# Kernel tuning notes

Hardware: AMD Instinct MI355X
Metric: run time of the kernel (lower is better)

Reference implementation:

```python
import math
import jax, jax.numpy as jnp
from jax import lax
import numpy as np

D_MODEL = 1024
BATCH = 16
SEQ = 4096
DEPTH = 1

HEAD_DIM = 64
NSA_HEADS = 8
NSA_KV_HEADS = 2
NSA_GROUP = NSA_HEADS // NSA_KV_HEADS
SB_HEADS = 8
CMP_BLOCK = 32
CMP_STRIDE = 16
CMP_HIDDEN = HEAD_DIM
SEL_BLOCK = 64
SEL_TOPK = 16
WINDOW = 512
NSA_QBLOCK = 64
SB_QBLOCK = 128
N_BUCKETS = 32
MAX_DISTANCE = 128
D_FF = 4 * D_MODEL
EPS = 1e-6
FORCED_BONUS = 1e4
NEG_BLOCK = -1e9
NEG_LOGIT = -1e30

Q_A_W = NSA_HEADS * HEAD_DIM
KV_A_W = NSA_KV_HEADS * HEAD_DIM
GATE_A_W = NSA_HEADS * 3
SB_W = SB_HEADS * HEAD_DIM
IN_SPLITS = (Q_A_W, KV_A_W, KV_A_W, KV_A_W, KV_A_W, KV_A_W, KV_A_W, GATE_A_W, SB_W, SB_W, SB_W, D_MODEL, D_MODEL)
IN_WIDTH = Q_A_W + 6 * KV_A_W + GATE_A_W + 3 * SB_W + 2 * D_MODEL


def rms_norm(x, g):
    x32 = x.astype(jnp.float32)
    y = x32 * lax.rsqrt(jnp.mean(x32 * x32, axis=-1, keepdims=True) + EPS)
    return (y * g.astype(jnp.float32)).astype(x.dtype)


def rel_bucket(dist):
    n = jnp.maximum(dist, 0)
    max_exact = N_BUCKETS // 2
    nf = jnp.maximum(n, 1).astype(jnp.float32)
    large = max_exact + (jnp.log(nf / max_exact) / math.log(MAX_DISTANCE / max_exact) * (N_BUCKETS - max_exact)).astype(jnp.int32)
    large = jnp.minimum(large, N_BUCKETS - 1)
    return jnp.where(n < max_exact, n, large)


def masked_softmax(logits, mask):
    masked = jnp.where(mask, logits, NEG_LOGIT)
    m = jnp.max(masked, axis=-1, keepdims=True)
    e = jnp.where(mask, jnp.exp(masked - m), 0.0)
    return e / jnp.maximum(jnp.sum(e, axis=-1, keepdims=True), 1e-30)


def compress_blocks(src, pos, w1, w2):
    B, S = src.shape[0], src.shape[1]
    nc = (S - CMP_BLOCK) // CMP_STRIDE + 1
    idx = jnp.arange(nc)[:, None] * CMP_STRIDE + jnp.arange(CMP_BLOCK)[None, :]
    blk = src[:, idx] + pos[None, None, :, None, :]
    blk = blk.transpose(0, 1, 3, 2, 4).reshape(B, nc, NSA_KV_HEADS, CMP_BLOCK * HEAD_DIM)
    return jax.nn.silu(blk @ w1) @ w2


def cmp_to_sel_overlap(nc, nsel):
    c_start = jnp.arange(nc) * CMP_STRIDE
    s_start = jnp.arange(nsel) * SEL_BLOCK
    ov = jnp.minimum(c_start[:, None] + CMP_BLOCK, s_start[None, :] + SEL_BLOCK) - jnp.maximum(c_start[:, None], s_start[None, :])
    return jnp.clip(ov, 0, CMP_BLOCK).astype(jnp.float32) / CMP_BLOCK


def nsa_attention(q, k_cmp, v_cmp, k_slc, v_slc, k_win, v_win, gates, rel_bias):
    B, S = q.shape[0], q.shape[1]
    nc = k_cmp.shape[1]
    nsel = S // SEL_BLOCK
    n_top = min(SEL_TOPK, nsel)
    scale = HEAD_DIM ** -0.5
    cmp_last = jnp.arange(nc) * CMP_STRIDE + CMP_BLOCK - 1
    overlap = cmp_to_sel_overlap(nc, nsel)
    tbl = rel_bias.astype(jnp.float32)
    tbl_g = tbl.reshape(N_BUCKETS, NSA_KV_HEADS, NSA_GROUP)
    ksel = k_slc.reshape(B, nsel, SEL_BLOCK, NSA_KV_HEADS, HEAD_DIM).transpose(0, 3, 1, 2, 4)
    vsel = v_slc.reshape(B, nsel, SEL_BLOCK, NSA_KV_HEADS, HEAD_DIM).transpose(0, 3, 1, 2, 4)
    kw_pad = jnp.pad(k_win, ((0, 0), (WINDOW, 0), (0, 0), (0, 0)))
    vw_pad = jnp.pad(v_win, ((0, 0), (WINDOW, 0), (0, 0), (0, 0)))
    bidx = jnp.arange(B)[:, None, None, None]
    hidx = jnp.arange(NSA_KV_HEADS)[None, :, None, None]
    blk = jnp.arange(nsel)
    tok_in_blk = jnp.arange(SEL_BLOCK)
    win_off = jnp.arange(WINDOW + NSA_QBLOCK)

    def head_bias(dist):
        b = tbl[rel_bucket(dist)]
        return jnp.moveaxis(b, -1, 0).reshape(NSA_KV_HEADS, NSA_GROUP, dist.shape[0], dist.shape[1])

    def block(i):
        start = i * NSA_QBLOCK
        t = start + jnp.arange(NSA_QBLOCK)
        qb = lax.dynamic_slice_in_dim(q, start, NSA_QBLOCK, axis=1)
        gb = lax.dynamic_slice_in_dim(gates, start, NSA_QBLOCK, axis=1)
        dist_c = t[:, None] - cmp_last[None, :]
        s_c = jnp.einsum('bqhgd,bchd->bhgqc', qb, k_cmp).astype(jnp.float32) * scale + head_bias(dist_c)
        p_c = masked_softmax(s_c, dist_c >= 0)
        o_c = jnp.einsum('bhgqc,bchd->bqhgd', p_c.astype(v_cmp.dtype), v_cmp)
        imp = jnp.einsum('bhgqc,cn->bhqn', p_c, overlap)
        cur = (t // SEL_BLOCK)[:, None]
        forced = (blk == 0) | (blk == cur) | (blk == cur - 1)
        imp = jnp.where(blk > cur, NEG_BLOCK, imp + jnp.where(forced, FORCED_BONUS, 0.0))
        _, top = lax.top_k(imp, n_top)
        kg = ksel[bidx, hidx, top]
        vg = vsel[bidx, hidx, top]
        tok = top[..., None] * SEL_BLOCK + tok_in_blk
        dist_s = t[:, None, None] - tok
        bias_s = jnp.moveaxis(tbl_g[rel_bucket(dist_s), hidx[..., None]], -1, 2)
        s_s = jnp.einsum('bqhgd,bhqnkd->bhgqnk', qb, kg).astype(jnp.float32) * scale + bias_s
        shp = s_s.shape
        m_s = (dist_s >= 0)[:, :, None].reshape(B, NSA_KV_HEADS, 1, NSA_QBLOCK, -1)
        p_s = masked_softmax(s_s.reshape(shp[0], shp[1], shp[2], shp[3], -1), m_s).reshape(shp)
        o_s = jnp.einsum('bhgqnk,bhqnkd->bqhgd', p_s.astype(vg.dtype), vg)
        kwb = lax.dynamic_slice_in_dim(kw_pad, start, WINDOW + NSA_QBLOCK, axis=1)
        vwb = lax.dynamic_slice_in_dim(vw_pad, start, WINDOW + NSA_QBLOCK, axis=1)
        s_pos = start - WINDOW + win_off
        dist_w = t[:, None] - s_pos[None, :]
        m_w = (dist_w >= 0) & (dist_w < WINDOW) & (s_pos >= 0)[None, :]
        s_w = jnp.einsum('bqhgd,bkhd->bhgqk', qb, kwb).astype(jnp.float32) * scale + head_bias(dist_w)
        p_w = masked_softmax(s_w, m_w)
        o_w = jnp.einsum('bhgqk,bkhd->bqhgd', p_w.astype(vwb.dtype), vwb)
        return gb[..., 0:1] * o_c + gb[..., 1:2] * o_s + gb[..., 2:3] * o_w

    out = lax.map(block, jnp.arange(S // NSA_QBLOCK))
    return jnp.swapaxes(out, 0, 1).reshape(B, S, NSA_HEADS * HEAD_DIM)


def stick_breaking_attention(q, k, v):
    B, S = q.shape[0], q.shape[1]
    scale = HEAD_DIM ** -0.5
    key_pos = jnp.arange(S)

    def block(i):
        start = i * SB_QBLOCK
        t = start + jnp.arange(SB_QBLOCK)
        qb = lax.dynamic_slice_in_dim(q, start, SB_QBLOCK, axis=1)
        z = jnp.einsum('bqhd,bshd->bhqs', qb, k).astype(jnp.float32) * scale
        mask = key_pos[None, :] < t[:, None]
        log_keep = jnp.where(mask, jax.nn.log_sigmoid(-z), 0.0)
        suffix = lax.cumsum(log_keep, axis=3, reverse=True) - log_keep
        a = jnp.where(mask, jnp.exp(jax.nn.log_sigmoid(z) + suffix), 0.0)
        return jnp.einsum('bhqs,bshd->bqhd', a.astype(v.dtype), v)

    out = lax.map(block, jnp.arange(S // SB_QBLOCK))
    return jnp.swapaxes(out, 0, 1).reshape(B, S, SB_HEADS * HEAD_DIM)


def setup_inputs(seed: int = 0) -> dict:
    key = jax.random.key(seed)
    ks = jax.random.split(key, 20)
    f32 = jnp.float32
    nrm = lambda k, shape, s: jax.random.normal(k, shape, f32) * s
    gain = lambda k, shape: 1.0 + 0.02 * jax.random.normal(k, shape, f32)
    return {
        'x': nrm(ks[0], (BATCH, SEQ, D_MODEL), 1.0),
        'c': nrm(ks[1], (BATCH, D_MODEL), 1.0),
        'rel_bias': nrm(ks[2], (N_BUCKETS, NSA_HEADS), 0.5),
        'ada_w': nrm(ks[3], (DEPTH, D_MODEL, 6 * D_MODEL), 0.5 * D_MODEL ** -0.5),
        'ada_b': nrm(ks[4], (DEPTH, 6 * D_MODEL), 0.02),
        'norm1_g': gain(ks[5], (DEPTH, D_MODEL)),
        'norm2_g': gain(ks[6], (DEPTH, D_MODEL)),
        'w_in': nrm(ks[7], (DEPTH, D_MODEL, IN_WIDTH), D_MODEL ** -0.5),
        'cmp_pos': nrm(ks[8], (DEPTH, CMP_BLOCK, HEAD_DIM), 0.5),
        'cmp_k_w1': nrm(ks[9], (DEPTH, CMP_BLOCK * HEAD_DIM, CMP_HIDDEN), (CMP_BLOCK * HEAD_DIM) ** -0.5),
        'cmp_k_w2': nrm(ks[10], (DEPTH, CMP_HIDDEN, HEAD_DIM), CMP_HIDDEN ** -0.5),
        'cmp_v_w1': nrm(ks[11], (DEPTH, CMP_BLOCK * HEAD_DIM, CMP_HIDDEN), (CMP_BLOCK * HEAD_DIM) ** -0.5),
        'cmp_v_w2': nrm(ks[12], (DEPTH, CMP_HIDDEN, HEAD_DIM), CMP_HIDDEN ** -0.5),
        'q_norm_g': gain(ks[13], (DEPTH, HEAD_DIM)),
        'k_norm_g': gain(ks[14], (DEPTH, 3, HEAD_DIM)),
        'w_up_nsa': nrm(ks[15], (DEPTH, Q_A_W, D_MODEL), Q_A_W ** -0.5),
        'w_up_sb': nrm(ks[16], (DEPTH, SB_W, D_MODEL), SB_W ** -0.5),
        'w_out': nrm(ks[17], (DEPTH, D_MODEL, D_MODEL), D_MODEL ** -0.5),
        'mlp_w1': nrm(ks[18], (DEPTH, D_MODEL, D_FF), D_MODEL ** -0.5),
        'mlp_w2': nrm(ks[19], (DEPTH, D_FF, D_MODEL), D_FF ** -0.5),
    }


def reference(x, c, rel_bias, ada_w, ada_b, norm1_g, norm2_g, w_in, cmp_pos, cmp_k_w1, cmp_k_w2, cmp_v_w1, cmp_v_w2, q_norm_g, k_norm_g, w_up_nsa, w_up_sb, w_out, mlp_w1, mlp_w2):
    B, S, _ = x.shape
    split_at = np.cumsum(IN_SPLITS)[:-1].tolist()
    kv_shape = (B, S, NSA_KV_HEADS, HEAD_DIM)
    sb_shape = (B, S, SB_HEADS, HEAD_DIM)
    h = x
    for layer in range(DEPTH):
        mod = jax.nn.silu(c) @ ada_w[layer] + ada_b[layer]
        shift1, scale1, gate1, shift2, scale2, gate2 = [m[:, None, :] for m in jnp.split(mod, 6, axis=-1)]
        u = rms_norm(h, norm1_g[layer]) * (1 + scale1) + shift1
        z = u @ w_in[layer]
        q_a, kc, vc, ksl, vsl, kwn, vwn, g_a, q_b, k_b, v_b, m_a, m_b = jnp.split(z, split_at, axis=-1)
        q_a = rms_norm(q_a.reshape(B, S, NSA_HEADS, HEAD_DIM), q_norm_g[layer]).reshape(B, S, NSA_KV_HEADS, NSA_GROUP, HEAD_DIM)
        k_cmp = rms_norm(compress_blocks(kc.reshape(kv_shape), cmp_pos[layer], cmp_k_w1[layer], cmp_k_w2[layer]), k_norm_g[layer, 0])
        v_cmp = compress_blocks(vc.reshape(kv_shape), cmp_pos[layer], cmp_v_w1[layer], cmp_v_w2[layer])
        k_slc = rms_norm(ksl.reshape(kv_shape), k_norm_g[layer, 1])
        k_win = rms_norm(kwn.reshape(kv_shape), k_norm_g[layer, 2])
        g_nsa = jax.nn.sigmoid(g_a).reshape(B, S, NSA_KV_HEADS, NSA_GROUP, 3)
        y_a = nsa_attention(q_a, k_cmp, v_cmp, k_slc, vsl.reshape(kv_shape), k_win, vwn.reshape(kv_shape), g_nsa, rel_bias) @ w_up_nsa[layer]
        y_b = stick_breaking_attention(q_b.reshape(sb_shape), k_b.reshape(sb_shape), v_b.reshape(sb_shape)) @ w_up_sb[layer]
        mixed = (jax.nn.sigmoid(m_a) * y_a + jax.nn.sigmoid(m_b) * y_b) @ w_out[layer]
        h = h + gate1 * mixed
        u2 = rms_norm(h, norm2_g[layer]) * (1 + scale2) + shift2
        ff = jnp.square(jax.nn.relu(u2 @ mlp_w1[layer])) @ mlp_w2[layer]
        h = h + gate2 * ff
    return h
```

## Files before the change

kernel.hip:

```cpp
#include <hip/hip_runtime.h>
#include <hip/hip_cooperative_groups.h>
#include <cstdio>
#include <cstdint>
namespace cg = cooperative_groups;

constexpr int NB = 16, S = 4096, DM = 1024, M = NB * S, FF = 4096;
constexpr int ZW = 4864;
constexpr int ZQ = 0, ZKC = 512, ZVC = 640, ZKS = 768, ZVS = 896, ZKW = 1024, ZVW = 1152, ZQB = 1280, ZKB = 1792, ZVB = 2304, ZMA = 2816, ZMB = 3840;
constexpr int NIN = 5120;
constexpr size_t MiB = (size_t)1 << 20;
constexpr size_t WS_WIN = 1 * MiB, WS_WUPA = 11 * MiB, WS_WUPB = 12 * MiB, WS_WOUT = 13 * MiB, WS_W1 = 15 * MiB, WS_W2 = 23 * MiB;
constexpr size_t WS_MOD = 31 * MiB, WS_PW1 = 31 * MiB + 400 * 1024, WS_CW1K = 31 * MiB + 512 * 1024, WS_CW1V = WS_CW1K + 256 * 1024;
constexpr size_t WS_KC = 32 * MiB, WS_VCT = 33 * MiB, WS_VST = 34 * MiB, WS_VWT = 50 * MiB, WS_VBT = 66 * MiB;
constexpr size_t WS_XN = 130 * MiB, WS_ATTA = 258 * MiB, WS_ATTB = 322 * MiB, WS_Z = 386 * MiB, WS_G = 994 * MiB, WS_ROWSS = 1000 * MiB, WS_SW = 1001 * MiB, WS_END = 1002 * MiB;
constexpr float LOG2E = 1.4426950408889634f, LN2 = 0.6931471805599453f;
#ifndef REP_NSA
#define REP_NSA 1
#endif
#ifndef REP_SB
#define REP_SB 1
#endif
#define REP_P0 1
#define REP_P1 1
#define REP_P3 1
// ... 806 lines not shown
        unsigned pw[16]; PACK_P(pw, s0, s1);
        pv_tile(lds + (it & 3) * STG_BYTES + 8192, pw, col, hi, oc0, oc1);
    }
    LDS_WAIT();
    unsigned long long mysel = 0ull, wsel = 0ull;
    {
        const unsigned long long curmask = (i == 63) ? ~0ull : ((1ull << (i + 1)) - 1ull);
        const int want = i + 1 < 16 ? i + 1 : 16;
        const int n = lane;
        LAS float* vbuf = (LAS float*)(lds + MISC4_OFF + 256 + wave * 256);
        for (int q = 0; q < 8; ++q) {
            float v = impw[q * 64 + n] + (n > 0 ? impw3[q * 64 + n - 1] : 0.f) + ((n == 0 || n == i || n == i - 1) ? 1.0e4f : 0.f);
            v = (n <= i) ? v : -1.0e9f;
            vbuf[n] = v;
            LDS_WAIT();
            int cgt = 0;
#pragma unroll
            for (int m4 = 0; m4 < 16; ++m4) { const f32x4 w = *(const LAS f32x4*)(vbuf + 4 * m4); cgt += (w.x > v ? 1 : 0) + (w.y > v ? 1 : 0) + (w.z > v ? 1 : 0) + (w.w > v ? 1 : 0); }
            LDS_WAIT();
            unsigned long long sel = __ballot(cgt < 16) & curmask;
            if (__builtin_popcountll(sel) != want) {
                int rank = 0;
#pragma unroll 8
                for (int mm = 0; mm < 64; ++mm) { const float vm = vbuf[mm]; rank += (vm > v || (vm == v && mm < n)) ? 1 : 0; }
                LDS_WAIT();
                sel = __ballot(rank < 16) & curmask;
            }
            if (qp == q) mysel = sel;
            wsel |= sel;
        }
    }
    LDS_WAIT();
#pragma unroll
    for (int r = 0; r < 16; ++r) { accs[r * 64] = oc0[r] * g_c; accs[(16 + r) * 64] = oc1[r] * g_c; }
    if (lane == 0) selor[wave] = wsel;
    __syncthreads();
    unsigned long long U = 0ull;
#pragma unroll
    for (int w = 0; w < 8; ++w) U |= selor[w];
    U = ((unsigned long long)__builtin_amdgcn_readfirstlane((unsigned)(U >> 32)) << 32) | (unsigned long long)__builtin_amdgcn_readfirstlane((unsigned)U);
    const v4u onesu = {0x3f803f80u, 0x3f803f80u, 0x3f803f80u, 0x3f803f80u};
    const bf16x8 ones = __builtin_bit_cast(bf16x8, onesu);
    constexpr float THR = 8.0f;
#pragma unroll 1
    for (int mode = 0; mode < 2; ++mode) {
        const bf16* Kb = Z + (size_t)b * S * ZW + (mode ? ZKW : ZKS) + hkv * 64;
        const bf16* Vb = Z + (size_t)b * S * ZW + (mode ? ZVW : ZVS) + hkv * 64;
        unsigned long long Tm;
        if (mode == 0) Tm = U;
        else { const int jlo = i >= 8 ? i - 8 : 0; const unsigned long long hm = (i == 63) ? ~0ull : ((1ull << (i + 1)) - 1ull); Tm = hm & ~((1ull << jlo) - 1ull); }
        const unsigned long long wm = mode ? Tm : wsel;
        const unsigned long long lm = mode ? Tm : mysel;
        const int dmax = mode ? 512 : 0x40000000;
        f32x16 o0, o1, os, cfar;
#pragma unroll
        for (int r = 0; r < 16; ++r) { o0[r] = 0.f; o1[r] = 0.f; os[r] = 0.f; }
        float mref = fastp ? qnorm * pmisc[mode] + pmisc[8 + head] : 0.f;
#pragma unroll
        for (int r = 0; r < 16; ++r) cfar[r] = bias_far - mref;
        const int nt = __builtin_popcountll(Tm);
        unsigned long long irem = Tm, crem = Tm;
        for (int k = 0; k < 3 && k < nt; ++k) { const int ji = msb64(irem); irem &= ~(1ull << ji); rg.issue(Kb + (size_t)ji * 64 * ZW, ZW, Vb + (size_t)ji * 64 * ZW, ZW, k); }
        if (fastp) {
        for (int it = 0; it < nt; ++it) {
            const int j = msb64(crem); crem &= ~(1ull << j);
            const int ahead = nt - 1 - it;
            RING_WAIT(ahead);
            if (it + 3 < nt) { const int ji = msb64(irem); irem &= ~(1ull << ji); rg.issue(Kb + (size_t)ji * 64 * ZW, ZW, Vb + (size_t)ji * 64 * ZW, ZW, (it + 3) & 3); }
                if ((wm >> j) & 1ull) {
                    const LAS unsigned char* stg = lds + (it & 3) * STG_BYTES;
                    const int dj = i - j;
                    const bool lsel = (lm >> j) & 1ull;
                    const int db = 64 * dj + tq - 4 * hi;
#pragma unroll
                    for (int hf = 0; hf < 2; ++hf) {
                        f32x16 s; unsigned pw[8];
                        if (dj <= 2) {
                            qk_half(stg, qf, col, hi, hf, s, -mref);
                            const LAS float* l2p = (const LAS float*)(lds + LUT2_OFF) + head * 260 + db + 5;
#pragma unroll
                            for (int r = 0; r < 16; ++r) { const float x = s[r] + l2p[63 - KKOF(hf, r)]; s[r] = (lsel && KKOF(hf, r) <= db) ? ex2(x) : 0.f; }
#pragma unroll
                            for (int r = 0; r < 8; ++r) pw[r] = pk2(s[2 * r], s[2 * r + 1]);
                        } else if (dj == 8) {
                            qk_half_c(stg, qf, col, hi, hf, s, cfar);
#pragma unroll
                            for (int r = 0; r < 16; ++r) { const int d_ = db - KKOF(hf, r); s[r] = (lsel && d_ < dmax) ? ex2(s[r]) : 0.f; }
#pragma unroll
                            for (int r = 0; r < 8; ++r) pw[r] = pk2(s[2 * r], s[2 * r + 1]);
                        } else {
                            qk_half_c(stg, qf, col, hi, hf, s, cfar);
#pragma unroll
                            for (int r = 0; r < 8; ++r) { const unsigned w_ = pk2(ex2(s[2 * r]), ex2(s[2 * r + 1])); pw[r] = lsel ? w_ : 0u; }
                        }
                        pv_half_tr(stg + 8192, pw, tra, hf, o0, o1, os, ones);
                    }
                }
        }
        } else {
        for (int it = 0; it < nt; ++it) {
            const int j = msb64(crem); crem &= ~(1ull << j);
            const int ahead = nt - 1 - it;
            RING_WAIT(ahead);
            if (it + 3 < nt) { const int ji = msb64(irem); irem &= ~(1ull << ji); rg.issue(Kb + (size_t)ji * 64 * ZW, ZW, Vb + (size_t)ji * 64 * ZW, ZW, (it + 3) & 3); }
            if ((wm >> j) & 1ull) {
                const LAS unsigned char* stg = lds + (it & 3) * STG_BYTES;
                const int dj = i - j;
                const bool nearb = dj <= 2;
                const bool lsel = (lm >> j) & 1ull;
                const int db = 64 * dj + tq - 4 * hi;
#pragma unroll
                for (int hf = 0; hf < 2; ++hf) {
                    f32x16 s;
                    float mx = NEGBIG;
                    if (nearb) {
                        qk_half(stg, qf, col, hi, hf, s, -mref);
#pragma unroll
                        for (int r = 0; r < 16; ++r) { const int d_ = db - KKOF(hf, r); const float x = s[r] + lut[min(max(d_, 0), 127)]; s[r] = (lsel && d_ >= 0) ? x : NEGBIG; mx = fmaxf(mx, s[r]); }
                    } else if (dj == 8) {
                        qk_half(stg, qf, col, hi, hf, s, bias_far - mref);
#pragma unroll
                        for (int r = 0; r < 16; ++r) { const int d_ = db - KKOF(hf, r); s[r] = (lsel && d_ < dmax) ? s[r] : NEGBIG; mx = fmaxf(mx, s[r]); }
                    } else {
                        qk_half(stg, qf, col, hi, hf, s, lsel ? bias_far - mref : NEGBIG);
#pragma unroll
                        for (int r = 0; r < 16; ++r) mx = fmaxf(mx, s[r]);
                    }
                    { auto rr_ = __builtin_amdgcn_permlane32_swap(__float_as_uint(mx), __float_as_uint(mx), false, false); mx = fmaxf(__uint_as_float(rr_[0]), __uint_as_float(rr_[1])); }
                    if (dj == 0 && hf == 0) {
                        mref = mx;
#pragma unroll
                        for (int r = 0; r < 16; ++r) s[r] -= mx;
                    } else if (__any(mx > THR)) {
                        const float dl = mx > THR ? mx : 0.f; mref += dl; const float scl = ex2(-dl);
#pragma unroll
                        for (int r = 0; r < 16; ++r) s[r] -= dl;
                        o0 = o0 * scl; o1 = o1 * scl; os = os * scl;
                    }
                    unsigned pw[8];
#pragma unroll
                    for (int r = 0; r < 8; ++r) pw[r] = pk2(ex2(s[2 * r]), ex2(s[2 * r + 1]));
                    pv_half_tr(stg + 8192, pw, tra, hf, o0, o1, os, ones);
                }
            }
        }
        }
        WAITV_BAR(0);
        l = os[0];
        const float f = (mode ? g_w : g_s) * (l > 0.f ? rcp(l) : 0.f);
        if (mode == 0) {
#pragma unroll
            for (int r = 0; r < 16; ++r) { accs[r * 64] += o0[r] * f; accs[(16 + r) * 64] += o1[r] * f; }
        } else {
            bf16* O = (bf16*)(ws + WS_ATTA) + tok * 1024 + head * 64 + 4 * hi;
#pragma unroll
            for (int r = 0; r < 16; ++r) { o0[r] = accs[r * 64] + o0[r] * f; o1[r] = accs[(16 + r) * 64] + o1[r] * f; }
#pragma unroll
            for (int k4 = 0; k4 < 4; ++k4) {
                v2u w0; w0.x = pk2(o0[4 * k4], o0[4 * k4 + 1]); w0.y = pk2(o0[4 * k4 + 2], o0[4 * k4 + 3]);
                v2u w1; w1.x = pk2(o1[4 * k4], o1[4 * k4 + 1]); w1.y = pk2(o1[4 * k4 + 2], o1[4 * k4 + 3]);
                *(v2u*)(O + 8 * k4) = w0; *(v2u*)(O + 32 + 8 * k4) = w1;
            }
        }
    }
}

template <bool MK> __device__ __forceinline__ void sb_scan(f32x16& s0, f32x16& s1, int db, int hi, float& R) {
            f32x16 k0, k1;
#pragma unroll
            for (int r = 0; r < 16; ++r) {
                const float e0 = ex2(fminf(s0[r], 80.f)), e1 = ex2(fminf(s1[r], 80.f));
                const float p0 = rcp(1.0f + e0), p1 = rcp(1.0f + e1);
                s0[r] = e0 * p0; s1[r] = e1 * p1;
                k0[r] = (!MK || KKOF(0, r) < db) ? p0 : 1.0f; k1[r] = (!MK || KKOF(1, r) < db) ? p1 : 1.0f;
            }
            float g4[8], pg[8], E[8];
#pragma unroll
            for (int k4 = 0; k4 < 4; ++k4) { g4[k4] = (k0[4 * k4] * k0[4 * k4 + 1]) * (k0[4 * k4 + 2] * k0[4 * k4 + 3]); g4[4 + k4] = (k1[4 * k4] * k1[4 * k4 + 1]) * (k1[4 * k4 + 2] * k1[4 * k4 + 3]); }
#pragma unroll
            for (int G = 0; G < 8; ++G) pg[G] = __shfl_xor(g4[G], 32);
            E[7] = 1.0f;
#pragma unroll
            for (int G = 6; G >= 0; --G) E[G] = E[G + 1] * (g4[G + 1] * pg[G + 1]);
            const float T = E[0] * (g4[0] * pg[0]);
#pragma unroll
            for (int G = 0; G < 8; ++G) {
                const float base = R * E[G] * (hi == 0 ? pg[G] : 1.0f);
                const int k4 = G & 3;
                if (G < 4) {
                    const float u3 = base, u2 = u3 * k0[4 * k4 + 3], u1 = u2 * k0[4 * k4 + 2], u0 = u1 * k0[4 * k4 + 1];
                    s0[4 * k4 + 3] = (!MK || KKOF(0, 4 * k4 + 3) < db) ? s0[4 * k4 + 3] * u3 : 0.f;
                    s0[4 * k4 + 2] = (!MK || KKOF(0, 4 * k4 + 2) < db) ? s0[4 * k4 + 2] * u2 : 0.f;
                    s0[4 * k4 + 1] = (!MK || KKOF(0, 4 * k4 + 1) < db) ? s0[4 * k4 + 1] * u1 : 0.f;
                    s0[4 * k4 + 0] = (!MK || KKOF(0, 4 * k4 + 0) < db) ? s0[4 * k4 + 0] * u0 : 0.f;
                } else {
                    const float u3 = base, u2 = u3 * k1[4 * k4 + 3], u1 = u2 * k1[4 * k4 + 2], u0 = u1 * k1[4 * k4 + 1];
                    s1[4 * k4 + 3] = (!MK || KKOF(1, 4 * k4 + 3) < db) ? s1[4 * k4 + 3] * u3 : 0.f;
                    s1[4 * k4 + 2] = (!MK || KKOF(1, 4 * k4 + 2) < db) ? s1[4 * k4 + 2] * u2 : 0.f;
                    s1[4 * k4 + 1] = (!MK || KKOF(1, 4 * k4 + 1) < db) ? s1[4 * k4 + 1] * u1 : 0.f;
                    s1[4 * k4 + 0] = (!MK || KKOF(1, 4 * k4 + 0) < db) ? s1[4 * k4 + 0] * u0 : 0.f;
                }
            }
            R *= T;
}

__device__ __forceinline__ void sb_unit(const Params& p, LAS unsigned char* lds, int b, int hp, int qb, int tid, int lane, int wave) {
    asm volatile("" : "+v"(tid)); lane = tid & 63;
    unsigned char* ws = p.ws;
    const bf16* Z = (const bf16*)(ws + WS_Z);
    const int col = lane & 31, hi = lane >> 5, w4 = wave & 3, hsel = wave >> 2, h = 2 * hp + hsel;
    const int t = 128 * qb + 32 * w4 + col;
    const size_t tok = (size_t)b * S + t;
    const int tmaxw = 128 * qb + 32 * w4 + 31;
    LAS int* flags = (LAS int*)(lds + MISC4_OFF + 128);
    Ring rg; rg.init(lds, lane, wave);
    bf16x8 qf[4];
#pragma unroll
    for (int d0 = 0; d0 < 4; ++d0) { const v4u raw = *(const v4u*)(Z + tok * ZW + ZQB + h * 64 + d0 * 16 + hi * 8);
        constexpr float QS = 0.125f * LOG2E;
        v4u sc; sc.x = pk2(bflo(raw.x) * QS, bfhi(raw.x) * QS); sc.y = pk2(bflo(raw.y) * QS, bfhi(raw.y) * QS);
        sc.z = pk2(bflo(raw.z) * QS, bfhi(raw.z) * QS); sc.w = pk2(bflo(raw.w) * QS, bfhi(raw.w) * QS);
        qf[d0] = __builtin_bit_cast(bf16x8, sc); }
    const bf16* Kb = Z + (size_t)b * S * ZW + ZKB + 2 * hp * 64;
    const bf16* Vb = Z + (size_t)b * S * ZW + ZVB + 2 * hp * 64;
    const TrAddr tra = tr_addr(lane);
    f32x16 o0, o1;
#pragma unroll
    for (int r = 0; r < 16; ++r) { o0[r] = 0.f; o1[r] = 0.f; }
    float R = 1.0f; bool dead = false;
    const int jtop = 2 * qb + 1, nt = jtop + 1;
    if (tid < 16) flags[tid] = 0;
    RING_DRAIN();
    for (int k = 0; k < 3 && k < nt; ++k) rg.issue4(Kb + (size_t)(jtop - k) * 64 * ZW, Vb + (size_t)(jtop - k) * 64 * ZW, ZW, k);
    for (int it = 0; it < nt; ++it) {
        const int j = jtop - it;
        const int ahead = nt - 1 - it;
        RING_WAIT4(ahead);
        if (it > 0) { int alld = 1;
#pragma unroll
            for (int w = 0; w < 8; ++w) alld &= flags[((it - 1) & 1) * 8 + w];
            if (alld) break; }
        if (it + 3 < nt) rg.issue4(Kb + (size_t)(j - 3) * 64 * ZW, Vb + (size_t)(j - 3) * 64 * ZW, ZW, (it + 3) & 3);
        if (!dead && 64 * j < tmaxw) {
            const LAS unsigned char* stg = lds + (it & 3) * (2 * STG_BYTES) + hsel * STG_BYTES;
            f32x16 s0, s1;
            qk_tile(stg, qf, col, hi, s0, s1, 0.f);
            const int db = t - 64 * j - 4 * hi;
            if (64 * j + 63 < tmaxw - 31) sb_scan<false>(s0, s1, db, hi, R); else sb_scan<true>(s0, s1, db, hi, R);
            unsigned pw[16]; PACK_P(pw, s0, s1);
            pv_tile_tr(stg + 8192, pw, tra, o0, o1);
            dead = __all(R < 1.0e-44f);
        }
        if (lane == 0) flags[(it & 1) * 8 + wave] = dead ? 1 : 0;
    }
    WAITV_BAR(0);
    bf16* O = (bf16*)(ws + WS_ATTA) + tok * 1024 + 512 + h * 64 + 4 * hi;
#pragma unroll
    for (int k4 = 0; k4 < 4; ++k4) {
        v2u w0; w0.x = pk2(o0[4 * k4], o0[4 * k4 + 1]); w0.y = pk2(o0[4 * k4 + 2], o0[4 * k4 + 3]);
        v2u w1; w1.x = pk2(o1[4 * k4], o1[4 * k4 + 1]); w1.y = pk2(o1[4 * k4 + 2], o1[4 * k4 + 3]);
        *(v2u*)(O + 8 * k4) = w0; *(v2u*)(O + 32 + 8 * k4) = w1;
    }
}

__device__ __forceinline__ void phase4(const Params& p, LAS unsigned char* lds, int tid, int lane, int wave) {
    for (int vb = blockIdx.x; vb < 256; vb += gridDim.x) {
    const int v = (vb & 7) * 32 + (vb >> 3);
    __syncthreads();
    { const float* rel = p.in[2]; LAS float* lut = (LAS float*)(lds + LUT_OFF);
      for (int e = tid; e < 1024; e += 512) { const int head = e >> 7, dist = e & 127;
          int bk = dist; if (dist >= 16) { bk = 16 + (int)(logf((float)dist / 16.0f) / 2.0794415416798357f * 16.0f); bk = bk < 31 ? bk : 31; }
          lut[e] = rel[bk * 8 + head] * LOG2E; } }
    __syncthreads();
    { const LAS float* lut = (const LAS float*)(lds + LUT_OFF); LAS float* l2 = (LAS float*)(lds + LUT2_OFF);
      for (int e = tid; e < 8 * 260; e += 512) { const int head = e / 260, d = e % 260 - 68; l2[e] = d < 0 ? 0.f : lut[head * 128 + (d < 127 ? d : 127)]; } }
    if (wave == 0) { const float* qg = p.in[13]; const float* kg = p.in[14]; LAS float* pm = (LAS float*)(lds + MISC4_OFF + 2304); const LAS float* lut = (const LAS float*)(lds + LUT_OFF);
        float a = fabsf(qg[lane]), b1 = fabsf(kg[64 + lane]), b2 = fabsf(kg[128 + lane]);
#pragma unroll
        for (int o = 1; o < 64; o <<= 1) { a = fmaxf(a, __shfl_xor(a, o)); b1 = fmaxf(b1, __shfl_xor(b1, o)); b2 = fmaxf(b2, __shfl_xor(b2, o)); }
        float bm = -1.0e30f, ball = 0.f;
        if (lane < 8) {
            for (int d = 0; d < 128; ++d) bm = fmaxf(bm, lut[lane * 128 + d]);
            pm[8 + lane] = bm; }
        ball = lane < 8 ? bm : -1.0e30f;
#pragma unroll
        for (int o = 1; o < 64; o <<= 1) ball = fmaxf(ball, __shfl_xor(ball, o));
        const float kn1 = 8.0f * b1 * 1.004f, kn2 = 8.0f * b2 * 1.004f, qmax = 8.0f * a * 0.125f * LOG2E * 1.004f;
        const float worst = qmax * fmaxf(kn1, kn2) + fmaxf(ball, 0.f);
        if (lane == 0) { pm[0] = kn1; pm[1] = kn2; pm[2] = (worst < 48.0f) ? 1.0f : 0.0f; } }
    __syncthreads();
        { const int pair = v >> 3, s = v & 7, b = pair >> 1, hkv = pair & 1;
#pragma unroll 1
          for (int u = 0; u < 8; ++u) { const int i = (u & 1) ? (16 * (u >> 1) + 15 - s) : (16 * (u >> 1) + s);
 for (int rep_ = 0; rep_ < REP_NSA; ++rep_) nsa_unit(p, lds, b, hkv, i, tid, lane, wave);
 } }
        { const int pair = v >> 2, b = pair >> 2, hp = pair & 3;
#pragma unroll 1
          for (int u = 0; u < 8; ++u) { const int qb = (v & 3) + 4 * u;
 for (int rep_ = 0; rep_ < REP_SB; ++rep_) sb_unit(p, lds, b, hp, qb, tid, lane, wave);
 } }
    }
}

__global__ void __launch_bounds__(NWAVES * 64, 2) fwd_megakernel(Params p) {
    extern __shared__ __attribute__((aligned(16))) unsigned char lds_raw[];
    LAS unsigned char* lds = (LAS unsigned char*)lds_raw;
    cg::grid_group grid = cg::this_grid();
    int tid = threadIdx.x, lane = tid & 63, wave = __builtin_amdgcn_readfirstlane(tid >> 6);
#define RELAUNDER() do { tid = threadIdx.x; asm volatile("" : "+v"(tid)); lane = tid & 63; wave = __builtin_amdgcn_readfirstlane(tid >> 6); } while (0)
    unsigned char* ws = p.ws;
    bf16* XN = (bf16*)(ws + WS_XN); bf16* Zb = (bf16*)(ws + WS_Z); float* mod = (float*)(ws + WS_MOD);
    const int G = gridDim.x;

    RELAUNDER();
    for (int rep_ = 0; rep_ < REP_P0; ++rep_) { phase0(p, lds, tid, lane, wave); __syncthreads(); }
    grid.sync();
    RELAUNDER();
    for (int rep_ = 0; rep_ < REP_P1; ++rep_) norm_rows(p.in[0], p.in[5], mod, 0, 1024, XN, lane, wave);
    grid.sync();
    { pg8::Gemm g{XN, (const bf16*)(ws + WS_WIN), M, NIN, DM}; pg8::StaticOrder So; So.init(M, NIN, G, (int)blockIdx.x);
      pg8::EpiZ E{Zb, (float*)(ws + WS_G)};
      pg8::gemm_phase<pg8::EpiZ, pg8::StaticOrder, true, true>(lds, g, So, E); }
    grid.sync();
    RELAUNDER();
    for (int rep_ = 0; rep_ < REP_P3; ++rep_) { phase3(p, lds, tid, lane, wave, rep_ == 0); __syncthreads(); }
    grid.sync();
    RELAUNDER();
#ifndef SKIP_P4
    phase4(p, lds, tid, lane, wave);
#endif
    grid.sync();
    { pg8::Gemm g{(const bf16*)(ws + WS_ATTA), (const bf16*)(ws + WS_WUPA), M, DM, DM}; pg8::StaticOrder So; So.init(M, DM, G, (int)blockIdx.x);
      pg8::EpiUpF E{XN, Zb};
      pg8::gemm_phase<pg8::EpiUpF, pg8::StaticOrder, true, true>(lds, g, So, E); }
    grid.sync();
    { pg8::Gemm g{XN, (const bf16*)(ws + WS_WOUT), M, DM, DM}; pg8::StaticOrder So; So.init(M, DM, G, (int)blockIdx.x);
      pg8::EpiRes2 E{p.in[0], p.out, mod + 2048, p.in[6], mod + 4096, (bf16*)(ws + WS_ATTA), (float*)(ws + WS_ROWSS)};
      pg8::gemm_phase<pg8::EpiRes2, pg8::StaticOrder, true, true>(lds, g, So, E); }
    grid.sync();
    { pg8::Gemm g{(const bf16*)(ws + WS_ATTA), (const bf16*)(ws + WS_W1), M, FF, DM}; pg8::StaticOrder So; So.init(M, FF, G, (int)blockIdx.x);
      pg8::EpiRelu2N E{Zb, (const float*)(ws + WS_ROWSS), (const float*)(ws + WS_SW)};
      pg8::gemm_phase<pg8::EpiRelu2N, pg8::StaticOrder, true, true>(lds, g, So, E); }
    grid.sync();
    { pg8::Gemm g{Zb, (const bf16*)(ws + WS_W2), M, DM, FF}; pg8::StaticOrder So; So.init(M, DM, G, (int)blockIdx.x);
      pg8::EpiRes E{p.out, p.out, mod + 5120};
      pg8::gemm_phase<pg8::EpiRes, pg8::StaticOrder, true, true>(lds, g, So, E); }
}

extern "C" void kernel_launch(void* const* d_in, const int* in_sizes, int n_in, void* d_out, int out_size, void* d_ws, size_t ws_size, hipStream_t stream) {
    static int grid = 0;
    if (grid == 0) {
        if (n_in != 20 || ws_size < WS_END) { fprintf(stderr, "kernel_launch: unexpected inputs (n_in %d, ws %zu)\n", n_in, ws_size); grid = -1; return; }
        int dev = 0, cus = 0, per_cu = 0;
        hipGetDevice(&dev); hipDeviceGetAttribute(&cus, hipDeviceAttributeMultiprocessorCount, dev);
        if (hipFuncSetAttribute((const void*)fwd_megakernel, hipFuncAttributeMaxDynamicSharedMemorySize, LDS_BYTES) != hipSuccess) fprintf(stderr, "kernel_launch: hipFuncSetAttribute failed\n");
        if (hipOccupancyMaxActiveBlocksPerMultiprocessor(&per_cu, (const void*)fwd_megakernel, NWAVES * 64, LDS_BYTES) != hipSuccess || per_cu < 1) { fprintf(stderr, "kernel_launch: occupancy query gave %d\n", per_cu); per_cu = 1; }
        (void)hipGetLastError();
        grid = cus * per_cu;
    }
    if (grid < 0) return;
    Params p{};
    for (int i = 0; i < 20; ++i) p.in[i] = (const float*)d_in[i];
    p.out = (float*)d_out; p.ws = (unsigned char*)d_ws;
    void* args[] = {&p};
    hipError_t e = hipLaunchCooperativeKernel((const void*)fwd_megakernel, dim3(grid), dim3(NWAVES * 64), args, LDS_BYTES, stream);
    if (e != hipSuccess) fprintf(stderr, "kernel_launch: cooperative launch failed: %s (grid %d)\n", hipGetErrorString(e), grid);
}
```

Before: 3.261 ms.

## Replace cooperative grid.sync with hierarchical per-XCD atomic barrier

```diff
diff --git a/kernel.hip b/kernel.hip
--- a/kernel.hip
+++ b/kernel.hip
@@ -1132,10 +1132,84 @@
     }
 }
 
+#define XB_TMO      128
+#define XB_XCNT(j)  (256  + 64 * (j))
+#define XB_XSUB(j)  (1280 + 64 * (j))
+#define XB_XGEN(j)  (2304 + 64 * (j))
+#define XB_TOP      3328
+#define XB_TOPGEN   3392
+#define XCD_BAR_WORDS 3456
+#define XB_SPIN_CAP (1u << 18)
+
+__device__ __forceinline__ unsigned xb_ld(unsigned* p)              { return __hip_atomic_load(p, __ATOMIC_RELAXED, __HIP_MEMORY_SCOPE_AGENT); }
+__device__ __forceinline__ unsigned xb_add(unsigned* p, unsigned v) { return __hip_atomic_fetch_add(p, v, __ATOMIC_RELAXED, __HIP_MEMORY_SCOPE_AGENT); }
+__device__ __forceinline__ unsigned xb_xcc_id() { return (unsigned)__builtin_amdgcn_s_getreg((3 << 11) | 20) & 0xFu; }
+#define XB_SPIN(cond, bar) do { unsigned _sp = 0; while (cond) { __builtin_amdgcn_s_sleep(1); \
+    if ((++_sp & 255u) == 0u) { if (xb_ld(&(bar)[XB_TMO])) break; if (_sp > XB_SPIN_CAP) { atomicAdd(&(bar)[XB_TMO], 1u); break; } } } } while (0)
+
+struct XcdBarrier {
+    unsigned* bar; unsigned x;
+    volatile LAS unsigned* st;
+};
+
+__device__ __forceinline__ XcdBarrier xcd_barrier_post(unsigned* bar, volatile LAS unsigned* st) {
+    XcdBarrier b; b.bar = bar; b.x = xb_xcc_id(); b.st = st;
+    if (threadIdx.x == 0) (void)xb_add(&bar[XB_XCNT(b.x)], 1u);
+    return b;
+}
+__device__ __forceinline__ void xcd_barrier_complete(unsigned* bar, unsigned x, unsigned& nloc, unsigned& nx) {
+    const unsigned G = gridDim.x * gridDim.y * gridDim.z;
+    unsigned sum, cnt, mine, sp = 0u;
+    for (;;) {
+        sum = 0u; cnt = 0u; mine = 0u;
+#pragma unroll
+        for (unsigned j = 0; j < 16; ++j) { const unsigned c = xb_ld(&bar[XB_XCNT(j)]); sum += c; cnt += (c > 0u) ? 1u : 0u; mine = (j == x) ? c : mine; }
+        if (sum == G) break;
+        __builtin_amdgcn_s_sleep(1);
+        if ((++sp & 255u) == 0u) { if (xb_ld(&bar[XB_TMO])) break; if (sp > XB_SPIN_CAP) { atomicAdd(&bar[XB_TMO], 1u); break; } }
+    }
+    nloc = mine > 0u ? mine : 1u; nx = cnt > 0u ? cnt : 1u;
+}
+
+__device__ __forceinline__ void xcd_barrier(const XcdBarrier& b) {
+    asm volatile("s_waitcnt vmcnt(0)" ::: "memory");
+    __syncthreads();
+    if (threadIdx.x == 0) {
+        unsigned* bar = b.bar;
+        __builtin_amdgcn_s_waitcnt(0);
+        unsigned nloc = b.st[0], nx = b.st[1];
+        if (nloc == 0u) { xcd_barrier_complete(bar, b.x, nloc, nx); b.st[0] = nloc; b.st[1] = nx; }
+        const unsigned old = xb_add(&bar[XB_XSUB(b.x)], 1u);
+        const unsigned gen = old / nloc;
+        if (old + 1u == (gen + 1u) * nloc) {
+            __builtin_amdgcn_fence(__ATOMIC_RELEASE, "agent");
+            asm volatile("s_waitcnt vmcnt(0)" ::: "memory");
+            const unsigned og = xb_add(&bar[XB_TOP], 1u);
+            const unsigned tg = og / nx;
+            if (og + 1u == (tg + 1u) * nx) xb_add(&bar[XB_TOPGEN], 1u);
+            else XB_SPIN(xb_ld(&bar[XB_TOPGEN]) == tg, bar);
+            __builtin_amdgcn_fence(__ATOMIC_ACQUIRE, "agent");
+            xb_add(&bar[XB_XGEN(b.x)], 1u);
+            asm volatile("s_waitcnt vmcnt(0)" ::: "memory");
+        } else {
+            XB_SPIN(xb_ld(&bar[XB_XGEN(b.x)]) == gen, bar);
+            __builtin_amdgcn_fence(__ATOMIC_ACQUIRE, "agent");
+            asm volatile("s_waitcnt vmcnt(0)" ::: "memory");
+        }
+    }
+    __syncthreads();
+}
+
+constexpr int XB_LDS_OFF = LDS_BYTES - 16;
+constexpr size_t WS_BAR = 65536;
+
 __global__ void __launch_bounds__(NWAVES * 64, 2) fwd_megakernel(Params p) {
     extern __shared__ __attribute__((aligned(16))) unsigned char lds_raw[];
     LAS unsigned char* lds = (LAS unsigned char*)lds_raw;
     cg::grid_group grid = cg::this_grid();
+    if (threadIdx.x < 4) ((volatile LAS unsigned*)(lds + XB_LDS_OFF))[threadIdx.x] = 0u;
+    __syncthreads();
+    const XcdBarrier xbar = xcd_barrier_post((unsigned*)(p.ws + WS_BAR), (volatile LAS unsigned*)(lds + XB_LDS_OFF));
     int tid = threadIdx.x, lane = tid & 63, wave = __builtin_amdgcn_readfirstlane(tid >> 6);
 #define RELAUNDER() do { tid = threadIdx.x; asm volatile("" : "+v"(tid)); lane = tid & 63; wave = __builtin_amdgcn_readfirstlane(tid >> 6); } while (0)
     unsigned char* ws = p.ws;
@@ -1147,31 +1221,31 @@
     grid.sync();
     RELAUNDER();
     for (int rep_ = 0; rep_ < REP_P1; ++rep_) norm_rows(p.in[0], p.in[5], mod, 0, 1024, XN, lane, wave);
-    grid.sync();
+    xcd_barrier(xbar);
     { pg8::Gemm g{XN, (const bf16*)(ws + WS_WIN), M, NIN, DM}; pg8::StaticOrder So; So.init(M, NIN, G, (int)blockIdx.x);
       pg8::EpiZ E{Zb, (float*)(ws + WS_G)};
       pg8::gemm_phase<pg8::EpiZ, pg8::StaticOrder, true, true>(lds, g, So, E); }
-    grid.sync();
+    xcd_barrier(xbar);
     RELAUNDER();
     for (int rep_ = 0; rep_ < REP_P3; ++rep_) { phase3(p, lds, tid, lane, wave, rep_ == 0); __syncthreads(); }
-    grid.sync();
+    xcd_barrier(xbar);
     RELAUNDER();
 #ifndef SKIP_P4
     phase4(p, lds, tid, lane, wave);
 #endif
-    grid.sync();
+    xcd_barrier(xbar);
     { pg8::Gemm g{(const bf16*)(ws + WS_ATTA), (const bf16*)(ws + WS_WUPA), M, DM, DM}; pg8::StaticOrder So; So.init(M, DM, G, (int)blockIdx.x);
       pg8::EpiUpF E{XN, Zb};
       pg8::gemm_phase<pg8::EpiUpF, pg8::StaticOrder, true, true>(lds, g, So, E); }
-    grid.sync();
+    xcd_barrier(xbar);
     { pg8::Gemm g{XN, (const bf16*)(ws + WS_WOUT), M, DM, DM}; pg8::StaticOrder So; So.init(M, DM, G, (int)blockIdx.x);
       pg8::EpiRes2 E{p.in[0], p.out, mod + 2048, p.in[6], mod + 4096, (bf16*)(ws + WS_ATTA), (float*)(ws + WS_ROWSS)};
       pg8::gemm_phase<pg8::EpiRes2, pg8::StaticOrder, true, true>(lds, g, So, E); }
-    grid.sync();
+    xcd_barrier(xbar);
     { pg8::Gemm g{(const bf16*)(ws + WS_ATTA), (const bf16*)(ws + WS_W1), M, FF, DM}; pg8::StaticOrder So; So.init(M, FF, G, (int)blockIdx.x);
       pg8::EpiRelu2N E{Zb, (const float*)(ws + WS_ROWSS), (const float*)(ws + WS_SW)};
       pg8::gemm_phase<pg8::EpiRelu2N, pg8::StaticOrder, true, true>(lds, g, So, E); }
-    grid.sync();
+    xcd_barrier(xbar);
     { pg8::Gemm g{Zb, (const bf16*)(ws + WS_W2), M, DM, FF}; pg8::StaticOrder So; So.init(M, DM, G, (int)blockIdx.x);
       pg8::EpiRes E{p.out, p.out, mod + 5120};
       pg8::gemm_phase<pg8::EpiRes, pg8::StaticOrder, true, true>(lds, g, So, E); }
@@ -1189,6 +1263,7 @@
         grid = cus * per_cu;
     }
     if (grid < 0) return;
+    if (hipMemsetAsync(d_ws, 0, 1 << 20, stream) != hipSuccess) { fprintf(stderr, "kernel_launch: hipMemsetAsync of the barrier words failed\n"); return; }
     Params p{};
     for (int i = 0; i < 20; ++i) p.in[i] = (const float*)d_in[i];
     p.out = (float*)d_out; p.ws = (unsigned char*)d_ws;
```

Measured after the change: 3.137 ms. 3.8% less time.
